# Kernel optimization log

Measured on AMD Instinct MI355X. Metric: run time of the kernel, lower is better.

Reference implementation:

```python
import math
import jax, jax.numpy as jnp
from jax import lax
import numpy as np

D_MODEL = 2048
BATCH = 8
SEQ = 2048
DEPTH = 2

HEAD_DIM = 64
BLOCK_Q = 128
EPS = 1e-6
NEG = -1e30
BIG = 1e4
N_BUCKETS = 32
MAX_DISTANCE = 128
A_HEADS = 16
A_KV_HEADS = 2
A_WINDOW = 128
B_HEADS = 16
B_KV_GROUPS = 2
CMP_BLOCK = 32
CMP_STRIDE = 16
CMP_HIDDEN = 256
SLC_BLOCK = 64
SLC_TOPK = 8
B_WINDOW = 512
N_GATES = 3
BIAS_HEADS = A_HEADS + B_HEADS
A_Q = A_HEADS * HEAD_DIM
A_KV = A_KV_HEADS * HEAD_DIM
B_Q = B_HEADS * HEAD_DIM
B_KV = B_KV_GROUPS * HEAD_DIM
EVEN_SPLITS = [A_Q, A_KV, A_KV, B_Q, B_KV, B_KV, B_KV, B_KV, B_KV, B_KV, B_HEADS * N_GATES]
EVEN_IN = sum(EVEN_SPLITS)
EVEN_OUT = A_Q + B_Q
C_HEADS = 16
Q_LORA = 768
KV_LORA = 512
NOPE_DIM = 128
ROPE_DIM = 64
V_DIM = 128
ROPE_THETA = 10000.0
ODD_IN = Q_LORA + KV_LORA + ROPE_DIM
ODD_OUT = C_HEADS * V_DIM
D_FF = 4 * D_MODEL


def rmsnorm(x, g):
    xf = x.astype(jnp.float32)
    y = xf * lax.rsqrt(jnp.mean(xf * xf, axis=-1, keepdims=True) + EPS)
    return (y * g.astype(jnp.float32)).astype(x.dtype)


def t5_bucket(dist):
    dist = jnp.maximum(dist, 0)
    max_exact = N_BUCKETS // 2
    d = jnp.maximum(dist, 1).astype(jnp.float32)
    large = max_exact + (jnp.log(d / max_exact) / math.log(MAX_DISTANCE / max_exact)
                         * (N_BUCKETS - max_exact)).astype(jnp.int32)
    large = jnp.minimum(large, N_BUCKETS - 1)
    return jnp.where(dist < max_exact, dist, large)


def softmax_f32(logits):
    return jax.nn.softmax(logits.astype(jnp.float32), axis=-1)


def band_keys(k, n_prev):
    b, s, g, d = k.shape
    nb = s // BLOCK_Q
    kb = k.reshape(b, nb, BLOCK_Q, g, d)
    kp = jnp.pad(kb, ((0, 0), (n_prev, 0), (0, 0), (0, 0), (0, 0)))
    return jnp.concatenate([kp[:, j:j + nb] for j in range(n_prev + 1)], axis=2)


def banded_gqa(q, k, v, window, bias_table, sinks=None):
    b, s, h, d = q.shape
    g = k.shape[2]
    hpg = h // g
    nb = s // BLOCK_Q
    n_prev = (window - 1 + BLOCK_Q - 1) // BLOCK_Q
    kl = (n_prev + 1) * BLOCK_Q
    kb = band_keys(k, n_prev)
    vb = band_keys(v, n_prev)
    qb = q.reshape(b, nb, BLOCK_Q, g, hpg, d)
    logits = jnp.einsum('bnqgjd,bnkgd->bngjqk', qb, kb).astype(jnp.float32) * (d ** -0.5)
    qpos = jnp.arange(nb)[:, None] * BLOCK_Q + jnp.arange(BLOCK_Q)[None]
    kpos = (jnp.arange(nb)[:, None] - n_prev) * BLOCK_Q + jnp.arange(kl)[None]
    dist = qpos[:, :, None] - kpos[:, None, :]
    valid = (dist >= 0) & (dist < window) & (kpos[:, None, :] >= 0)
    bias = bias_table[t5_bucket(dist)].astype(jnp.float32)
    bias = bias.reshape(nb, BLOCK_Q, kl, g, hpg).transpose(0, 3, 4, 1, 2)
    logits = jnp.where(valid[:, None, None], logits + bias, NEG)
    if sinks is not None:
        sink = sinks.astype(jnp.float32).reshape(g, hpg)[None, None, :, :, None, None]
        sink = jnp.broadcast_to(sink, logits.shape[:-1] + (1,))
        p = softmax_f32(jnp.concatenate([logits, sink], axis=-1))[..., :-1]
    else:
        p = softmax_f32(logits)
    out = jnp.einsum('bngjqk,bnkgd->bnqgjd', p.astype(v.dtype), vb)
    return out.reshape(b, s, h, d)


def compress_blocks(k, pos_emb, w1, w2):
    b, s, g, d = k.shape
    nc = (s - CMP_BLOCK) // CMP_STRIDE + 1
    idx = jnp.arange(nc)[:, None] * CMP_STRIDE + jnp.arange(CMP_BLOCK)[None]
    blocks = k[:, idx] + pos_emb[:, None, :]
    blocks = blocks.transpose(0, 1, 3, 2, 4).reshape(b, nc, g, CMP_BLOCK * d)
    return jax.nn.gelu(blocks @ w1) @ w2


def nsa_attention(q, kc_raw, vc_raw, ks, vs, kw, vw, gates, bias_table,
                  cmp_pos_k, cmp_pos_v, cmp_k_w1, cmp_k_w2, cmp_v_w1, cmp_v_w2):
    b, s, h, d = q.shape
    g = kc_raw.shape[2]
    hpg = h // g
    scale = d ** -0.5
    tpos = jnp.arange(s)
    kc = compress_blocks(kc_raw, cmp_pos_k, cmp_k_w1, cmp_k_w2)
    vc = compress_blocks(vc_raw, cmp_pos_v, cmp_v_w1, cmp_v_w2)
    nc = kc.shape[1]
    qg = q.reshape(b, s, g, hpg, d)
    logits = jnp.einsum('bsgjd,bcgd->bgjsc', qg, kc).astype(jnp.float32) * scale
    cend = jnp.arange(nc) * CMP_STRIDE + CMP_BLOCK - 1
    cdist = tpos[:, None] - cend[None, :]
    cbias = bias_table[t5_bucket(cdist)].astype(jnp.float32)
    cbias = cbias.reshape(s, nc, g, hpg).transpose(2, 3, 0, 1)
    logits = jnp.where(cdist >= 0, logits + cbias, NEG)
    any_visible = (tpos >= CMP_BLOCK - 1).astype(jnp.float32)[:, None]
    p_cmp = softmax_f32(logits) * any_visible
    o_cmp = jnp.einsum('bgjsc,bcgd->bsgjd', p_cmp.astype(vc.dtype), vc).reshape(b, s, h, d)
    ns = s // SLC_BLOCK
    c_start = np.arange(nc) * CMP_STRIDE
    s_start = np.arange(ns) * SLC_BLOCK
    overlap = ((c_start[:, None] <= s_start[None] + SLC_BLOCK - 1) &
               (c_start[:, None] + CMP_BLOCK - 1 >= s_start[None])).astype(np.float32)
    p_slc = jnp.einsum('bgsc,cn->bgsn', p_cmp.sum(axis=2), jnp.asarray(overlap))
    blk = jnp.arange(ns)[None, :]
    cur = tpos[:, None] // SLC_BLOCK
    forced = (blk == 0) | (blk == cur) | (blk == cur - 1)
    future = blk * SLC_BLOCK > tpos[:, None]
    score = jnp.where(future, NEG, jnp.where(forced, BIG, p_slc))
    k_eff = min(SLC_TOPK, ns)
    _, sel = lax.top_k(score, k_eff)
    kblk = ks.reshape(b, ns, SLC_BLOCK, g, d).transpose(0, 3, 1, 2, 4)
    vblk = vs.reshape(b, ns, SLC_BLOCK, g, d).transpose(0, 3, 1, 2, 4)
    bi = jnp.arange(b)[:, None, None, None]
    gi = jnp.arange(g)[None, :, None, None]
    table_g = bias_table.reshape(N_BUCKETS, g, hpg)
    nb = s // BLOCK_Q

    def slc_chunk(args):
        qc, selc, qpos = args
        kg = kblk[bi, gi, selc]
        vg = vblk[bi, gi, selc]
        lg = jnp.einsum('bqgjd,bgqkld->bgjqkl', qc, kg).astype(jnp.float32) * scale
        kpos = selc[..., None] * SLC_BLOCK + jnp.arange(SLC_BLOCK)
        dist = qpos[None, None, :, None, None] - kpos
        bias = table_g[t5_bucket(dist), gi[..., None]].astype(jnp.float32)
        bias = bias.transpose(0, 1, 5, 2, 3, 4)
        lg = jnp.where((dist >= 0)[:, :, None], lg + bias, NEG)
        shp = lg.shape
        p = softmax_f32(lg.reshape(shp[:4] + (shp[4] * shp[5],))).reshape(shp)
        return jnp.einsum('bgjqkl,bgqkld->bqgjd', p.astype(vg.dtype), vg)

    q_chunks = qg.reshape(b, nb, BLOCK_Q, g, hpg, d).transpose(1, 0, 2, 3, 4, 5)
    sel_chunks = sel.reshape(b, g, nb, BLOCK_Q, k_eff).transpose(2, 0, 1, 3, 4)
    pos_chunks = tpos.reshape(nb, BLOCK_Q)
    o_slc = lax.map(slc_chunk, (q_chunks, sel_chunks, pos_chunks))
    o_slc = o_slc.transpose(1, 0, 2, 3, 4, 5).reshape(b, s, h, d)
    o_win = banded_gqa(q, kw, vw, B_WINDOW, bias_table)
    gt = jax.nn.sigmoid(gates.astype(jnp.float32)).astype(q.dtype)
    return gt[..., 0:1] * o_cmp + gt[..., 1:2] * o_slc + gt[..., 2:3] * o_win


def even_mixer(h, w_in, sinks, rel_bias, cmp_pos_k, cmp_pos_v, cmp_k_w1, cmp_k_w2,
               cmp_v_w1, cmp_v_w2, w_out):
    b, s, _ = h.shape
    proj = h @ w_in
    cuts = [int(c) for c in np.cumsum(EVEN_SPLITS)[:-1]]
    qa, ka, va, qb, kcb, vcb, ksb, vsb, kwb, vwb, gate = jnp.split(proj, cuts, axis=-1)
    heads = lambda t, n: t.reshape(b, s, n, HEAD_DIM)
    o_a = banded_gqa(heads(qa, A_HEADS), heads(ka, A_KV_HEADS), heads(va, A_KV_HEADS),
                     A_WINDOW, rel_bias[:, :A_HEADS], sinks)
    o_b = nsa_attention(heads(qb, B_HEADS), heads(kcb, B_KV_GROUPS), heads(vcb, B_KV_GROUPS),
                        heads(ksb, B_KV_GROUPS), heads(vsb, B_KV_GROUPS),
                        heads(kwb, B_KV_GROUPS), heads(vwb, B_KV_GROUPS),
                        gate.reshape(b, s, B_HEADS, N_GATES), rel_bias[:, A_HEADS:],
                        cmp_pos_k, cmp_pos_v, cmp_k_w1, cmp_k_w2, cmp_v_w1, cmp_v_w2)
    o = jnp.concatenate([o_a.reshape(b, s, A_Q), o_b.reshape(b, s, B_Q)], axis=-1)
    return o @ w_out


def apply_rope(x, cos, sin):
    half = x.shape[-1] // 2
    x1, x2 = x[..., :half], x[..., half:]
    return jnp.concatenate([x1 * cos - x2 * sin, x2 * cos + x1 * sin], axis=-1).astype(x.dtype)


def odd_mixer(h, w_in, q_norm, w_q_up, kv_norm, w_kv_up, w_out):
    b, s, _ = h.shape
    proj = h @ w_in
    cq, ckv, k_rope = jnp.split(proj, [Q_LORA, Q_LORA + KV_LORA], axis=-1)
    q = (rmsnorm(cq, q_norm) @ w_q_up).reshape(b, s, C_HEADS, NOPE_DIM + ROPE_DIM)
    q_nope, q_rope = q[..., :NOPE_DIM], q[..., NOPE_DIM:]
    kv = (rmsnorm(ckv, kv_norm) @ w_kv_up).reshape(b, s, C_HEADS, NOPE_DIM + V_DIM)
    k_nope, v = kv[..., :NOPE_DIM], kv[..., NOPE_DIM:]
    inv = 1.0 / (ROPE_THETA ** (jnp.arange(0, ROPE_DIM, 2, dtype=jnp.float32) / ROPE_DIM))
    ang = jnp.arange(s, dtype=jnp.float32)[:, None] * inv[None]
    cos, sin = jnp.cos(ang), jnp.sin(ang)
    q_rope = apply_rope(q_rope, cos[None, :, None, :], sin[None, :, None, :])
    k_rope = apply_rope(k_rope, cos[None], sin[None])
    scale = (NOPE_DIM + ROPE_DIM) ** -0.5
    kpos = jnp.arange(s)
    nb = s // BLOCK_Q

    def att_chunk(args):
        qn, qr, qpos = args
        lg = (jnp.einsum('bqhd,bkhd->bhqk', qn, k_nope) +
              jnp.einsum('bqhr,bkr->bhqk', qr, k_rope)).astype(jnp.float32) * scale
        lg = jnp.where(kpos[None, :] <= qpos[:, None], lg, NEG)
        p = softmax_f32(lg)
        return jnp.einsum('bhqk,bkhd->bqhd', p.astype(v.dtype), v)

    qn_c = q_nope.reshape(b, nb, BLOCK_Q, C_HEADS, NOPE_DIM).transpose(1, 0, 2, 3, 4)
    qr_c = q_rope.reshape(b, nb, BLOCK_Q, C_HEADS, ROPE_DIM).transpose(1, 0, 2, 3, 4)
    o = lax.map(att_chunk, (qn_c, qr_c, kpos.reshape(nb, BLOCK_Q)))
    o = o.transpose(1, 0, 2, 3, 4).reshape(b, s, ODD_OUT)
    return o @ w_out


def sqrelu_mlp(h, w_up, w_down):
    return jnp.square(jax.nn.relu(h @ w_up)) @ w_down


def setup_inputs(seed: int = 0) -> dict:
    key = jax.random.key(seed)
    ks = iter(jax.random.split(key, 40))
    ne = (DEPTH + 1) // 2
    no = DEPTH // 2
    f32 = jnp.float32

    def nrm(shape, fan_in):
        return jax.random.normal(next(ks), shape, f32) * (fan_in ** -0.5)

    def gain(shape):
        return 1.0 + 0.02 * jax.random.normal(next(ks), shape, f32)

    def small(shape, s):
        return s * jax.random.normal(next(ks), shape, f32)

# ... rest of the reference not shown
```

## Files before the change

kernel.hip:

```cpp
#include <hip/hip_runtime.h>
#include <hip/hip_cooperative_groups.h>
#include <cstdio>
#include <cstdint>
namespace cg = cooperative_groups;

#define DI __device__ __forceinline__
#define LAS __attribute__((address_space(3)))
typedef unsigned short bf16_t;
typedef short bf16x8 __attribute__((ext_vector_type(8)));
typedef short s16x4 __attribute__((ext_vector_type(4)));
typedef float f32x4 __attribute__((ext_vector_type(4)));
typedef float f32x2 __attribute__((ext_vector_type(2)));
typedef float f32x16 __attribute__((ext_vector_type(16)));
typedef unsigned u32x4 __attribute__((ext_vector_type(4)));
typedef unsigned u32x2 __attribute__((ext_vector_type(2)));
typedef __bf16 bf16v2 __attribute__((ext_vector_type(2)));

DI unsigned pk2(float lo, float hi) { bf16v2 v = {(__bf16)lo, (__bf16)hi}; return __builtin_bit_cast(unsigned, v); }
DI int fresh_lane() { int l; asm volatile("v_mbcnt_lo_u32_b32 %0, -1, 0\n\tv_mbcnt_hi_u32_b32 %0, -1, %0" : "=v"(l)); return l; }
DI float shflx(float v, int lane, int k) { return __int_as_float(__builtin_amdgcn_ds_bpermute((lane ^ k) << 2, __float_as_int(v))); }
DI unsigned shflxu(unsigned v, int lane, int k) { return (unsigned)__builtin_amdgcn_ds_bpermute((lane ^ k) << 2, (int)v); }
DI float bflo(unsigned u) { return __uint_as_float(u << 16); }
DI float bfhi(unsigned u) { return __uint_as_float(u & 0xffff0000u); }
DI float bf2f(bf16_t v) { return __uint_as_float(((unsigned)v) << 16); }
// ... 251 lines not shown
        if constexpr (ALIGN_EPI) { if (wr == 1) PG8_BAR; }
    }
    PG8_WAIT_V(0);
    if constexpr (!ALIGN_EPI) { if (wr == 0) PG8_BAR; }
    PG8_BAR;
    if constexpr (Epi::AFTER_DRAIN) { E.fused(acc, cur, wr, wc, fr, fq, lds, wid, lane); S.done(cur); }
#undef PG8_SA
#undef PG8_SB
#undef PG8_STAGE
#undef PG8_LDA
#undef PG8_LDB
#undef PG8_MMA
#undef PG8_WAIT_V
#undef PG8_WAIT_L
#undef PG8_BAR
#undef PG8_SCHED
}
}

#define MFMA32(a, b, c) __builtin_amdgcn_mfma_f32_32x32x16_bf16((a), (b), (c), 0, 0, 0)
DI int crow(int reg, int h) { return (reg & 3) + 8 * (reg >> 2) + 4 * h; }
DI float fexp2(float x) { return __builtin_amdgcn_exp2f(x); }
DI bf16x8 pack8(const f32x16& x, int s) {
    u32x4 p; p.x = pk2(x[8 * s + 0], x[8 * s + 1]); p.y = pk2(x[8 * s + 2], x[8 * s + 3]); p.z = pk2(x[8 * s + 4], x[8 * s + 5]); p.w = pk2(x[8 * s + 6], x[8 * s + 7]);
    return __builtin_bit_cast(bf16x8, p);
}
DI bf16x8 tr_pair(LAS const unsigned char* p0, LAS const unsigned char* p1) {
    const s16x4 lo = __builtin_amdgcn_ds_read_tr16_b64_v4i16((LAS s16x4*)p0);
    const s16x4 hi = __builtin_amdgcn_ds_read_tr16_b64_v4i16((LAS s16x4*)p1);
    return __builtin_shufflevector(lo, hi, 0, 1, 2, 3, 4, 5, 6, 7);
}
template <int DQK, int KSTR> DI f32x16 st_block(const bf16x8 (&qf)[DQK / 16], LAS const unsigned char* Kt, int kb, int r, int h) {
    f32x16 s;
#pragma unroll
    for (int i = 0; i < 16; ++i) s[i] = 0.f;
    LAS const unsigned char* kp = Kt + (32 * kb + r) * KSTR + 16 * h;
#pragma unroll
    for (int kk = 0; kk < DQK / 16; ++kk) { const bf16x8 kf = *(LAS const bf16x8*)(kp + 32 * kk); s = MFMA32(kf, qf[kk], s); }
    return s;
}
template <int DV, int VSTR> DI void pv_block(f32x16 (&o)[DV / 32], const f32x16& p, LAS const unsigned char* Vt, int kb, int vlane) {
#pragma unroll
    for (int st = 0; st < 2; ++st) {
        const bf16x8 pf = pack8(p, st);
        LAS const unsigned char* vp = Vt + vlane + (32 * kb + 16 * st) * VSTR;
#pragma unroll
        for (int db = 0; db < DV / 32; ++db) { const bf16x8 vf = tr_pair(vp + 64 * db, vp + 8 * VSTR + 64 * db); o[db] = MFMA32(vf, pf, o[db]); }
    }
}
#define SCHED_FENCE() __builtin_amdgcn_sched_barrier(0)
#ifndef TC_CUT
#define TC_CUT 0
#endif
template <int DQK, int DV, int KSTR, int VSTR, int EARLYV>
DI void tile_qk(const bf16x8 (&qf)[DQK / 16], LAS const unsigned char* Kt, LAS const unsigned char* Vt, int r, int h, int vlane, f32x16& s0, f32x16& s1, bf16x8 (&vf0)[DV / 32]) {
    constexpr int NKK = DQK / 16, KC = 2, NCH = NKK / KC, NDB = DV / 32;
    static_assert(NKK % KC == 0, "chunking");
#pragma unroll
    for (int i = 0; i < 16; ++i) { s0[i] = 0.f; s1[i] = 0.f; }
    LAS const unsigned char* kp = Kt + r * KSTR + 16 * h;
    bf16x8 ka[2][KC], kb[2][KC];
#pragma unroll
    for (int kk = 0; kk < KC; ++kk) { ka[0][kk] = *(LAS const bf16x8*)(kp + 32 * kk); kb[0][kk] = *(LAS const bf16x8*)(kp + 32 * KSTR + 32 * kk); }
    LAS const unsigned char* vp = Vt + vlane;
    if (EARLYV >= 2) {
#pragma unroll
        for (int db = 0; db < NDB; ++db) vf0[db] = tr_pair(vp + 64 * db, vp + 8 * VSTR + 64 * db);
    }
#pragma unroll
    for (int c = 0; c < NCH; ++c) {
        if (c + 1 < NCH) {
#pragma unroll
            for (int kk = 0; kk < KC; ++kk) { ka[(c + 1) & 1][kk] = *(LAS const bf16x8*)(kp + 32 * ((c + 1) * KC + kk)); kb[(c + 1) & 1][kk] = *(LAS const bf16x8*)(kp + 32 * KSTR + 32 * ((c + 1) * KC + kk)); }
        }
        SCHED_FENCE();
#pragma unroll
        for (int kk = 0; kk < KC; ++kk) { s0 = MFMA32(ka[c & 1][kk], qf[c * KC + kk], s0); s1 = MFMA32(kb[c & 1][kk], qf[c * KC + kk], s1); }
        SCHED_FENCE();
    }
}
template <int DV, int VSTR, bool PLAINB, int EARLYV, class Fix>
DI void tile_sv(LAS const unsigned char* Vt, f32x16& s0, f32x16& s1, bf16x8 (&vf0)[DV / 32], f32x16 (&o)[DV / 32], float& m, float& l, int r, int h, int vlane, const Fix& fix, const bool plain, const float pb) {
    constexpr int NDB = DV / 32;
    LAS const unsigned char* vp = Vt + vlane;
    bf16x8 vf1[NDB];
    if (EARLYV < 2) {
#pragma unroll
        for (int db = 0; db < NDB; ++db) vf0[db] = tr_pair(vp + 64 * db, vp + 8 * VSTR + 64 * db);
    }
    if (EARLYV >= 1) {
#pragma unroll
        for (int db = 0; db < NDB; ++db) vf1[db] = tr_pair(vp + 16 * VSTR + 64 * db, vp + 24 * VSTR + 64 * db);
    }
    if (plain) {
        if (PLAINB) {
#pragma unroll
            for (int i = 0; i < 16; ++i) { s0[i] += pb; s1[i] += pb; }
        }
    } else {
#pragma unroll
        for (int i = 0; i < 16; ++i) s0[i] = fix(s0[i], crow(i, h));
        SCHED_FENCE();
#pragma unroll
        for (int i = 0; i < 16; ++i) s1[i] = fix(s1[i], 32 + crow(i, h));
        SCHED_FENCE();
    }
    float mx = NEGBIG;
#pragma unroll
    for (int i = 0; i < 16; ++i) mx = fmaxf(mx, fmaxf(s0[i], s1[i]));
    mx = fmaxf(mx, shflx(mx, r + 32 * h, 32));
    const float m_old = m, mn = fmaxf(m, mx), alpha = fexp2(m - mn);
    float rs = 0.f;
#pragma unroll
    for (int i = 0; i < 16; ++i) { s0[i] = fexp2(s0[i] - mn); s1[i] = fexp2(s1[i] - mn); rs += s0[i] + s1[i]; }
    rs += shflx(rs, r + 32 * h, 32);
    l = l * alpha + rs; m = mn;
    if (__any(mx > m_old)) {
#pragma unroll
        for (int db = 0; db < NDB; ++db) o[db] = o[db] * alpha;
    }
    SCHED_FENCE();
    if (EARLYV < 1) {
#pragma unroll
        for (int db = 0; db < NDB; ++db) vf1[db] = tr_pair(vp + 16 * VSTR + 64 * db, vp + 24 * VSTR + 64 * db);
    }
    {   const bf16x8 pf = pack8(s0, 0); SCHED_FENCE();
#pragma unroll
        for (int db = 0; db < NDB; ++db) o[db] = MFMA32(vf0[db], pf, o[db]);
#pragma unroll
        for (int db = 0; db < NDB; ++db) vf0[db] = tr_pair(vp + 32 * VSTR + 64 * db, vp + 40 * VSTR + 64 * db);
        SCHED_FENCE(); }
    {   const bf16x8 pf = pack8(s0, 1); SCHED_FENCE();
#pragma unroll
        for (int db = 0; db < NDB; ++db) o[db] = MFMA32(vf1[db], pf, o[db]);
#pragma unroll
        for (int db = 0; db < NDB; ++db) vf1[db] = tr_pair(vp + 48 * VSTR + 64 * db, vp + 56 * VSTR + 64 * db);
        SCHED_FENCE(); }
    {   const bf16x8 pf = pack8(s1, 0); SCHED_FENCE();
#pragma unroll
        for (int db = 0; db < NDB; ++db) o[db] = MFMA32(vf0[db], pf, o[db]);
        SCHED_FENCE(); }
    {   const bf16x8 pf = pack8(s1, 1); SCHED_FENCE();
#pragma unroll
        for (int db = 0; db < NDB; ++db) o[db] = MFMA32(vf1[db], pf, o[db]);
        SCHED_FENCE(); }
}
template <int DQK, int DV, int KSTR, int VSTR, bool PLAINB, int EARLYV, class Fix>
DI void tile_compute(const bf16x8 (&qf)[DQK / 16], LAS const unsigned char* Kt, LAS const unsigned char* Vt, f32x16 (&o)[DV / 32], float& m, float& l, int r, int h, int vlane, const Fix& fix, const bool plain, const float pb) {
    f32x16 s0, s1; bf16x8 vf0[DV / 32];
    tile_qk<DQK, DV, KSTR, VSTR, EARLYV>(qf, Kt, Vt, r, h, vlane, s0, s1, vf0);
    tile_sv<DV, VSTR, PLAINB, EARLYV>(Vt, s0, s1, vf0, o, m, l, r, h, vlane, fix, plain, pb);
}

constexpr int L0_KSTR = 144, L0_VSTR = 192, L0_KSZ = 64 * L0_KSTR, L0_BUF = L0_KSZ + 64 * L0_VSTR;
constexpr int OFIN_OFF = 2 * L0_BUF, MISC_OFF = 110592, BT_OFF = MISC_OFF, PSUM_OFF = MISC_OFF + 4096, PSLC_OFF = PSUM_OFF + 16384, SEL_OFF = PSLC_OFF + 32 * 33 * 4, SLOT_OFF = SEL_OFF + 128;
constexpr int LDS_BYTES = 139264;
static_assert(OFIN_OFF + 65536 <= MISC_OFF && SLOT_OFF + 4 <= LDS_BYTES - 16 && 8 * 16640 - 768 <= LDS_BYTES - 16, "LDS map");
struct KVSrc { const bf16_t* k; const bf16_t* v; int stride; };

template <int MODE> struct Fix0 {
    int tq, kpos0, W; LAS const float* bt; bool far, selbit; float bfar;
    DI float operator()(float s, int kl) const {
        if (MODE == 2) { const int c = kpos0 + kl, cd = tq - (16 * c + 31); const bool ok = cd >= 0 && c < 127; const int dd = cd < 0 ? 0 : (cd > 127 ? 127 : cd); return ok ? s + bt[dd] : NEGBIG; }
        const int dist = tq - (kpos0 + kl);
        const bool ok = MODE == 0 ? ((unsigned)dist < (unsigned)W) : (selbit && dist >= 0);
        float b = bfar; if (!far) { const int dd = dist < 0 ? 0 : (dist > 127 ? 127 : dist); b = bt[dd]; }
        return ok ? s + b : NEGBIG;
    }
};
struct FixPlain { float b; DI float operator()(float s, int) const { return s + b; } };
struct FixNone { DI float operator()(float s, int) const { return s; } };
DI u32x4 ldg16(const bf16_t* p) { return *(const u32x4*)p; }
template <int MODE, int EARLYV> DI void l0_run(unsigned tiles, const KVSrc src, LAS unsigned char* lds, const bf16x8 (&qf)[4], f32x16 (&o)[2], float& m, float& l,
                                   int tq, int t0, int W, unsigned selmask, LAS const float* bt, int tid, int r, int h, int vlane) {
    if (tiles == 0u) return;
    const int lrow = tid >> 3, lch = tid & 7; const unsigned goff = (unsigned)(lrow * src.stride + lch * 8) * 2u;
#define L0_LD(base, j) (*(const u32x4*)((const char*)((base) + (size_t)(64 * (j)) * src.stride) + goff))
    int jn = __builtin_ctz(tiles); tiles &= tiles - 1;
    {
        const u32x4 kreg = L0_LD(src.k, jn), vreg = L0_LD(src.v, jn);
        *(LAS u32x4*)(lds + lrow * L0_KSTR + lch * 16) = kreg; *(LAS u32x4*)(lds + L0_KSZ + lrow * L0_VSTR + lch * 16) = vreg;
    }
    __syncthreads();
    int buf = 0;
    for (;;) {
        const int j = jn; const bool more = tiles != 0u;
        u32x4 kreg, vreg;
        if (more) { jn = __builtin_ctz(tiles); tiles &= tiles - 1;
            kreg = L0_LD(src.k, jn); vreg = L0_LD(src.v, jn); }
        Fix0<MODE> fx; fx.tq = tq; fx.kpos0 = 64 * j; fx.W = W; fx.bt = bt; fx.bfar = bt[127];
        fx.far = (MODE != 2) && (t0 - (64 * j + 63) >= 113); fx.selbit = (selmask >> j) & 1u;
        LAS unsigned char* B = lds + buf * L0_BUF;
        bool plain = false;
        if (MODE == 0) plain = fx.far && (t0 + 31 - 64 * j < W);
        if (MODE == 1) plain = fx.far && __all(fx.selbit);
        tile_compute<64, 64, L0_KSTR, L0_VSTR, true, EARLYV>(qf, B, B + L0_KSZ, o, m, l, r, h, vlane, fx, plain, fx.bfar);
        if (more) { LAS unsigned char* Bn = lds + (buf ^ 1) * L0_BUF; *(LAS u32x4*)(Bn + lrow * L0_KSTR + lch * 16) = kreg; *(LAS u32x4*)(Bn + L0_KSZ + lrow * L0_VSTR + lch * 16) = vreg; }
        __syncthreads();
        if (!more) break;
        buf ^= 1;
    }
#undef L0_LD
}
DI int next_item(unsigned* ctr, LAS int* slot, int wave) {
    __syncthreads();
    if (wave == 0 && fresh_lane() == 0) *slot = (int)atomicAdd(ctr, 1u);
    __syncthreads();
    return *slot;
}
DI unsigned band_mask(int t0, int W) { const int lo = (t0 - W + 1 < 0 ? 0 : t0 - W + 1) >> 6, hi = (t0 + 31) >> 6; return (hi == 31 ? 0xffffffffu : ((1u << (hi + 1)) - 1u)) & ~((1u << lo) - 1u); }
template <int NDB> DI void store_o(const f32x16 (&o)[NDB], bf16_t* orow, int h) {
#pragma unroll
    for (int db = 0; db < NDB; ++db)
#pragma unroll
        for (int g = 0; g < 4; ++g) { u32x2 w; w.x = pk2(o[db][4 * g], o[db][4 * g + 1]); w.y = pk2(o[db][4 * g + 2], o[db][4 * g + 3]); *(u32x2*)(orow + 32 * db + 8 * g + 4 * h) = w; }
}

struct Ptrs {
    const float* in[23]; float* out; unsigned char* ws;
};
DI float sigmoidf_(float x) { return 1.0f / (1.0f + __expf(-x)); }

DI void mixerA_item(int item, unsigned char* ws, const float* sinks, LAS unsigned char* lds, int tid, int wave, int lane) {
    lane = fresh_lane(); tid = wave * 64 + lane;
    const int tt = item & 63, bg = item >> 6, b = bg >> 1, g = bg & 1, t0 = 32 * tt, hq = g * 8 + wave, r = lane & 31, h = lane >> 5, tq = t0 + r;
    const bf16_t* P0 = (const bf16_t*)(ws + WS_P0); const float* biasT = (const float*)(ws + WS_BIAS);
    LAS float* bt = (LAS float*)(lds + BT_OFF) + wave * 128; bt[lane] = biasT[hq * 128 + lane]; bt[lane + 64] = biasT[hq * 128 + lane + 64];
    const int i16 = lane & 15, vlane = ((i16 >> 2) + 4 * h) * L0_VSTR + 32 * ((lane >> 4) & 1) + 8 * (i16 & 3);
    const size_t rowb = (size_t)(b * SEQ + tq);
    bf16x8 qf[4];
#pragma unroll
    for (int kk = 0; kk < 4; ++kk) qf[kk] = __builtin_bit_cast(bf16x8, ldg16(P0 + rowb * EINP + hq * 64 + 16 * kk + 8 * h));
    f32x16 o[2];
#pragma unroll
    for (int i = 0; i < 16; ++i) { o[0][i] = 0.f; o[1][i] = 0.f; }
    float m = sinks[hq] * LOG2E, l = 1.0f;
    KVSrc src; src.k = P0 + (size_t)b * SEQ * EINP + 1024 + g * 64; src.v = P0 + (size_t)b * SEQ * EINP + 1152 + g * 64; src.stride = EINP;
    l0_run<0, 2>(band_mask(t0, 128), src, lds, qf, o, m, l, tq, t0, 128, 0u, bt, tid, r, h, vlane);
    const float inv = 1.0f / l; o[0] = o[0] * inv; o[1] = o[1] * inv;
    store_o<2>(o, (bf16_t*)(ws + WS_OB0) + rowb * DM + hq * 64, h);
}

DI void mixerB_item(int item, unsigned char* ws, LAS unsigned char* lds, int tid, int wave, int lane) {
    lane = fresh_lane(); tid = wave * 64 + lane;
    const int tt = 63 - (item >> 4), bg = item & 15, b = bg >> 1, g = bg & 1, t0 = 32 * tt, hq = g * 8 + wave, r = lane & 31, h = lane >> 5, tq = t0 + r;
    const bf16_t* P0 = (const bf16_t*)(ws + WS_P0); const float* biasT = (const float*)(ws + WS_BIAS);
    LAS float* bt = (LAS float*)(lds + BT_OFF) + wave * 128; bt[lane] = biasT[(16 + hq) * 128 + lane]; bt[lane + 64] = biasT[(16 + hq) * 128 + lane + 64];
    LAS unsigned* psum = (LAS unsigned*)(lds + PSUM_OFF); LAS unsigned* pslc = (LAS unsigned*)(lds + PSLC_OFF); LAS unsigned* sel = (LAS unsigned*)(lds + SEL_OFF);
    for (int i = tid; i < 4096; i += NTHR) psum[i] = 0u;
    const int i16 = lane & 15, vlane = ((i16 >> 2) + 4 * h) * L0_VSTR + 32 * ((lane >> 4) & 1) + 8 * (i16 & 3);
    const size_t rowb = (size_t)(b * SEQ + tq);
    bf16x8 qf[4];
#pragma unroll
    for (int kk = 0; kk < 4; ++kk) qf[kk] = __builtin_bit_cast(bf16x8, ldg16(P0 + rowb * EINP + 1280 + hq * 64 + 16 * kk + 8 * h));
    const bf16_t* gp = P0 + rowb * EINP + 3072 + hq * 3;
    f32x16 o[2];
    LAS float* OF = (LAS float*)(lds + OFIN_OFF) + tid;
    {
        const bf16_t* KC = (const bf16_t*)(ws + WS_KC); const bf16_t* VC = (const bf16_t*)(ws + WS_VC);
        const int lrow = tid >> 3, lch = tid & 7;
#pragma unroll
        for (int jt = 0; jt < 2; ++jt) {
            const size_t off = ((size_t)(b * 128 + 64 * jt + lrow) * 2 + g) * 64 + lch * 8;
            LAS unsigned char* B = lds + jt * L0_BUF;
            *(LAS u32x4*)(B + lrow * L0_KSTR + lch * 16) = ldg16(KC + off); *(LAS u32x4*)(B + L0_KSZ + lrow * L0_VSTR + lch * 16) = ldg16(VC + off);
        }
        __syncthreads();
#pragma unroll
        for (int i = 0; i < 16; ++i) { o[0][i] = 0.f; o[1][i] = 0.f; }
        float m = NEGBIG, l = 0.f;
        Fix0<2> fx; fx.tq = tq; fx.W = 0; fx.bt = bt; fx.far = false; fx.selbit = false; fx.bfar = 0.f;
        fx.kpos0 = 0;  tile_compute<64, 64, L0_KSTR, L0_VSTR, false, 0>(qf, lds, lds + L0_KSZ, o, m, l, r, h, vlane, fx, false, 0.f);
        fx.kpos0 = 64; tile_compute<64, 64, L0_KSTR, L0_VSTR, false, 0>(qf, lds + L0_BUF, lds + L0_BUF + L0_KSZ, o, m, l, r, h, vlane, fx, false, 0.f);
        const float inv = (tq >= 31 ? 1.0f : 0.0f) / l;
#pragma unroll 1
        for (int q = 0; q < 4; ++q) {
            f32x16 s = st_block<64, L0_KSTR>(qf, lds + (q >> 1) * L0_BUF, q & 1, r, h);
            fx.kpos0 = 64 * (q >> 1);
            LAS unsigned* pr = psum + r * 128 + 32 * q + 4 * h;
#pragma unroll
            for (int i = 0; i < 16; ++i) { const float p = fexp2(fx(s[i], 32 * (q & 1) + crow(i, h)) - m) * inv;
                __hip_atomic_fetch_add(pr + (i & 3) + 8 * (i >> 2), (unsigned)(p * 268435456.0f + 0.5f), __ATOMIC_RELAXED, __HIP_MEMORY_SCOPE_WORKGROUP); }
        }
        o[0] = o[0] * inv; o[1] = o[1] * inv;
        const float g0 = sigmoidf_(bf2f(gp[0]));
#pragma unroll
        for (int i = 0; i < 16; ++i) { OF[i * NTHR] = o[0][i] * g0; OF[(16 + i) * NTHR] = o[1][i] * g0; }
        asm volatile("" ::: "memory");
    }
    __syncthreads();
    {
        const int tok = tid >> 4, nn = tid & 15;
#pragma unroll
        for (int e = 0; e < 2; ++e) { const int n = nn + 16 * e; const int c0 = (4 * n - 1 < 0) ? 0 : 4 * n - 1, c1 = (4 * n + 3 > 126) ? 126 : 4 * n + 3; unsigned v = 0u;
            for (int c = c0; c <= c1; ++c) v += psum[tok * 128 + c];
            pslc[tok * 33 + n] = v; }
        __syncthreads();
        const int t = t0 + tok, cur = t >> 6, quota = 8 - (cur == 0 ? 1 : (cur == 1 ? 2 : 3));
        bool sb[2];
#pragma unroll
        for (int e = 0; e < 2; ++e) { const int n = nn + 16 * e;
            const bool forced = (n == 0) || (n == cur) || (n == cur - 1), cand = (n >= 1) && (n <= cur - 2);
            const unsigned v = pslc[tok * 33 + n]; int rank = 0;
            _Pragma("unroll 1") for (int n2 = 1; n2 <= cur - 2; ++n2) { const unsigned v2 = pslc[tok * 33 + n2]; rank += (v2 > v || (v2 == v && n2 < n)) ? 1 : 0; }
            sb[e] = forced || (cand && rank < quota); }
        const unsigned long long b0 = __ballot(sb[0]), b1 = __ballot(sb[1]);
        const int k = (lane >> 4);
        if (nn == 0) sel[tok] = (unsigned)((b0 >> (16 * k)) & 0xffffull) | ((unsigned)((b1 >> (16 * k)) & 0xffffull) << 16);
        __syncthreads();
    }
    const unsigned selm = sel[r];
    unsigned U = selm;
#pragma unroll
    for (int d = 1; d < 32; d <<= 1) U |= shflxu(U, lane, d);
    U = (unsigned)__builtin_amdgcn_readfirstlane((int)U);
    const size_t bbase = (size_t)b * SEQ * EINP;
    {
#pragma unroll
        for (int i = 0; i < 16; ++i) { o[0][i] = 0.f; o[1][i] = 0.f; }
        float m = NEGBIG, l = 0.f;
        KVSrc src; src.k = P0 + bbase + 2560 + g * 64; src.v = P0 + bbase + 2688 + g * 64; src.stride = EINP;
        l0_run<1, 0>(U, src, lds, qf, o, m, l, tq, t0, 0, selm, bt, tid, r, h, vlane);
        const float sc = sigmoidf_(bf2f(gp[1])) / l;
#pragma unroll
        for (int i = 0; i < 16; ++i) { OF[i * NTHR] += o[0][i] * sc; OF[(16 + i) * NTHR] += o[1][i] * sc; }
        asm volatile("" ::: "memory");
    }
    {
#pragma unroll
        for (int i = 0; i < 16; ++i) { o[0][i] = 0.f; o[1][i] = 0.f; }
        float m = NEGBIG, l = 0.f;
        KVSrc src; src.k = P0 + bbase + 2816 + g * 64; src.v = P0 + bbase + 2944 + g * 64; src.stride = EINP;
        l0_run<0, 0>(band_mask(t0, 512), src, lds, qf, o, m, l, tq, t0, 512, 0u, bt, tid, r, h, vlane);
        const float sc = sigmoidf_(bf2f(gp[2])) / l;
#pragma unroll
        for (int i = 0; i < 16; ++i) { o[0][i] = OF[i * NTHR] + o[0][i] * sc; o[1][i] = OF[(16 + i) * NTHR] + o[1][i] * sc; }
    }
    store_o<2>(o, (bf16_t*)(ws + WS_OB0) + rowb * DM + 1024 + hq * 64, h);
}

DI float gelu_tanh(float x) { const float u = 0.7978845608028654f * (x + 0.044715f * x * x * x); return 0.5f * x * (1.0f + tanhf(u)); }
DI void compress_item(int item, unsigned char* ws, const float* pos_k, const float* pos_v, LAS unsigned char* lds, int tid, int wave, int lane) {
    lane = fresh_lane(); tid = wave * 64 + lane;
    const int kv = item >> 6, rb = item & 63, r = lane & 31, h = lane >> 5;
    const bf16_t* P0 = (const bf16_t*)(ws + WS_P0);
    const float* pos = kv ? pos_v : pos_k;
    const bf16_t* w1t = (const bf16_t*)(ws + (kv ? WS_CW1V : WS_CW1K)); const bf16_t* w2t = (const bf16_t*)(ws + (kv ? WS_CW2V : WS_CW2K));
    bf16_t* dst = (bf16_t*)(ws + (kv ? WS_VC : WS_KC));
    int rho = 32 * rb + r; if (rho > 2031) rho = 2031;
    const int b = rho / 254, rem = rho % 254, c = rem >> 1, g = rem & 1;
    const bf16_t* src = P0 + (size_t)(b * SEQ + 16 * c) * EINP + (kv ? 2432 : 2304) + g * 64 + 8 * h;
    const bf16_t* wrow = w1t + (size_t)(32 * wave + r) * 2048 + 8 * h;
    const float* prow = pos + 8 * h;
    f32x16 acc;
#pragma unroll
    for (int i = 0; i < 16; ++i) acc[i] = 0.f;
#pragma unroll 4
    for (int kk = 0; kk < 128; ++kk) {
        const int l = kk >> 2, d = 16 * (kk & 3);
        const u32x4 a = ldg16(src + (size_t)l * EINP + d); const f32x4 p0 = *(const f32x4*)(prow + l * 64 + d), p1 = *(const f32x4*)(prow + l * 64 + d + 4);
        u32x4 aa; aa.x = pk2(bflo(a.x) + p0[0], bfhi(a.x) + p0[1]); aa.y = pk2(bflo(a.y) + p0[2], bfhi(a.y) + p0[3]);
        aa.z = pk2(bflo(a.z) + p1[0], bfhi(a.z) + p1[1]); aa.w = pk2(bflo(a.w) + p1[2], bfhi(a.w) + p1[3]);
        const bf16x8 bf = __builtin_bit_cast(bf16x8, ldg16(wrow + 16 * kk));
        acc = MFMA32(__builtin_bit_cast(bf16x8, aa), bf, acc);
    }
    LAS bf16_t* Hs = (LAS bf16_t*)lds;
#pragma unroll
    for (int i = 0; i < 16; ++i) { const float v = gelu_tanh(acc[i]); Hs[crow(i, h) * 264 + 32 * wave + r] = (bf16_t)(pk2(v, 0.f) & 0xffffu); }
    __syncthreads();
    if (wave < 2) {
        f32x16 a2;
#pragma unroll
        for (int i = 0; i < 16; ++i) a2[i] = 0.f;
#pragma unroll
        for (int kk = 0; kk < 16; ++kk) {
            const bf16x8 af = *(LAS const bf16x8*)(Hs + r * 264 + 16 * kk + 8 * h);
            const bf16x8 bf = __builtin_bit_cast(bf16x8, ldg16(w2t + (size_t)(32 * wave + r) * 256 + 16 * kk + 8 * h));
            a2 = MFMA32(af, bf, a2);
        }
#pragma unroll
        for (int i = 0; i < 16; ++i) { const int rr = 32 * rb + crow(i, h);
            if (rr < 2032) { const int b2 = rr / 254, rem2 = rr % 254; dst[((size_t)(b2 * 128 + (rem2 >> 1)) * 2 + (rem2 & 1)) * 64 + 32 * wave + r] = (bf16_t)(pk2(a2[i], 0.f) & 0xffffu); } }
    }
    __syncthreads();
}

constexpr int C_KSTR = 400, C_VSTR = 320, C_KSZ = 64 * C_KSTR, C_BUF = C_KSZ + 64 * C_VSTR;
struct FixC { int tq, kpos0; DI float operator()(float s, int kl) const { return (kpos0 + kl) <= tq ? s : NEGBIG; } };
template <int VAR> DI void mla_item(int item, unsigned char* ws, LAS unsigned char* lds, int tid, int wave, int lane) {
    lane = fresh_lane(); tid = wave * 64 + lane;
    const int qb = 7 - (item >> 7), bh = item & 127, b = bh >> 4, hh = bh & 15, r = lane & 31, h = lane >> 5, tq = qb * 256 + 32 * wave + r;
    const bf16_t* Q1 = (const bf16_t*)(ws + WS_Q1); const bf16_t* KV1 = (const bf16_t*)(ws + WS_KV1); const bf16_t* KR = (const bf16_t*)(ws + WS_KR);
    const int i16 = lane & 15, vlane = ((i16 >> 2) + 4 * h) * C_VSTR + 32 * ((lane >> 4) & 1) + 8 * (i16 & 3);
    const size_t rowb = (size_t)(b * SEQ + tq);
    bf16x8 qf[12];
#pragma unroll
    for (int kk = 0; kk < 12; ++kk) qf[kk] = __builtin_bit_cast(bf16x8, ldg16(Q1 + rowb * QUP + hh * 192 + 16 * kk + 8 * h));
    f32x16 o[4];
#pragma unroll
    for (int d = 0; d < 4; ++d)
#pragma unroll
        for (int i = 0; i < 16; ++i) o[d][i] = 0.f;
    float m = NEGBIG, l = 0.f;
    const int ntile = 4 * qb + 4;
    const bf16_t* kvb = KV1 + (size_t)b * SEQ * KVUP + hh * 256; const bf16_t* krb = KR + (size_t)b * SEQ * 64;
    const int vrow0 = tid >> 4, vch = tid & 15, rrow = tid >> 3, rch = tid & 7;
    const unsigned kvoff = (unsigned)(vrow0 * KVUP + vch * 8) * 2u, kroff = (unsigned)(rrow * 64 + rch * 8) * 2u;
    u32x4 kreg[3], vreg[2];
#define MLA_LOAD(j) do { const char* tb_ = (const char*)(kvb + (size_t)(64 * (j)) * KVUP); const char* rb_ = (const char*)(krb + (size_t)(64 * (j)) * 64); \
        kreg[0] = *(const u32x4*)(tb_ + kvoff); kreg[1] = *(const u32x4*)(tb_ + kvoff + 32u * KVUP * 2u); kreg[2] = *(const u32x4*)(rb_ + kroff); \
        vreg[0] = *(const u32x4*)(tb_ + kvoff + 256u); vreg[1] = *(const u32x4*)(tb_ + kvoff + 32u * KVUP * 2u + 256u); } while (0)
#define MLA_STORE(B) do { *(LAS u32x4*)((B) + vrow0 * C_KSTR + vch * 16) = kreg[0]; *(LAS u32x4*)((B) + (vrow0 + 32) * C_KSTR + vch * 16) = kreg[1]; *(LAS u32x4*)((B) + rrow * C_KSTR + 256 + rch * 16) = kreg[2]; \
        *(LAS u32x4*)((B) + C_KSZ + vrow0 * C_VSTR + vch * 16) = vreg[0]; *(LAS u32x4*)((B) + C_KSZ + (vrow0 + 32) * C_VSTR + vch * 16) = vreg[1]; } while (0)
    MLA_LOAD(0); MLA_STORE(lds);
    __syncthreads();
    const int tqmax = qb * 256 + 32 * wave + 31;
    for (int j = 0; j < ntile; ++j) {
        const bool more = (j + 1 < ntile);
        if (more) MLA_LOAD(j + 1);
        LAS unsigned char* B = lds + (j & 1) * C_BUF;
        if (64 * j <= tqmax) {
            FixC fx; fx.tq = tq; fx.kpos0 = 64 * j;
            tile_compute<192, 128, C_KSTR, C_VSTR, false, 1>(qf, B, B + C_KSZ, o, m, l, r, h, vlane, fx, 64 * j + 63 <= tqmax - 31  , 0.f);
        }
        if (more) { LAS unsigned char* Bn = lds + ((j + 1) & 1) * C_BUF; MLA_STORE(Bn); }
        __syncthreads();
    }
#undef MLA_LOAD
#undef MLA_STORE
    const float inv = 1.0f / l;
#pragma unroll
    for (int d = 0; d < 4; ++d) o[d] = o[d] * inv;
    store_o<4>(o, (bf16_t*)(ws + WS_OB1) + rowb * DM + hh * 128, h);
}

DI float wave_sum(float v, int lane) {
#pragma unroll
    for (int o = 1; o < 64; o <<= 1) v += shflx(v, lane, o);
    return v;
}
DI void wt_item(const float* W, int K, int N, int nblk, bf16_t* WT, const float* gk, int mode, LAS float* scr, int item, int lane) {
    const int kb = item / nblk, nb = item % nblk, k0 = 64 * kb, n0 = 64 * nb;
    const int lr = lane >> 4, lc = 4 * (lane & 15);
    const bool cvalid = (n0 + lc) < N;
    const float* wp = W + (size_t)(k0 + lr) * N + n0 + lc;
    f32x4 v[16];
#pragma unroll
    for (int r = 0; r < 16; ++r) v[r] = cvalid ? *(const f32x4*)(wp + (size_t)(4 * r) * N) : (f32x4){0.f, 0.f, 0.f, 0.f};
    if (gk) {
#pragma unroll
        for (int r = 0; r < 16; ++r) v[r] = v[r] * gk[k0 + 4 * r + lr];
    }
#pragma unroll
    for (int r = 0; r < 16; ++r) { LAS float* q = scr + (4 * r + lr) * 65 + lc; q[0] = v[r][0]; q[1] = v[r][1]; q[2] = v[r][2]; q[3] = v[r][3]; }
    const int nl = lane >> 3, c = lane & 7;
#pragma unroll
    for (int i = 0; i < 8; ++i) {
        const int ln = 8 * i + nl, n = n0 + ln; int srcl = ln; float scale = 1.0f;
        if (mode == 1) { if (n < 1024 || (n >= 1280 && n < 2304)) scale = 0.125f * LOG2E; }
        else if (mode == 2) { if (n >= 1280 && n < 1344) srcl = (ln >> 1) + 32 * (ln & 1); }
        else if (mode == 3) { if ((n % 192) >= 128) srcl = (ln >> 1) + 32 * (ln & 1); scale = 0.07216878364870322f * LOG2E; }
        const LAS float* sp = scr + (8 * c) * 65 + srcl;
        u32x4 o; o.x = pk2(sp[0 * 65] * scale, sp[1 * 65] * scale); o.y = pk2(sp[2 * 65] * scale, sp[3 * 65] * scale);
        o.z = pk2(sp[4 * 65] * scale, sp[5 * 65] * scale); o.w = pk2(sp[6 * 65] * scale, sp[7 * 65] * scale);
        *(u32x4*)(WT + (size_t)n * K + k0 + 8 * c) = o;
    }
}
#define WT_JOB(W_, K_, N_, NPAD_, DST_, GK_, MODE_) do { const int nblk_ = (NPAD_) / 64, cnt_ = ((K_) / 64) * nblk_; int first_ = (gw - wt_base) % ngw; if (first_ < 0) first_ += ngw; \
    for (int it_ = first_; it_ < cnt_; it_ += ngw) wt_item((W_), (K_), (N_), nblk_, (bf16_t*)(ws + (DST_)), (GK_), (MODE_), scr, it_, lane); wt_base = (wt_base + cnt_) % ngw; } while (0)
DI int t5_bucket(int d) {
    if (d < 16) return d;
    const int v = 16 + (int)(logf((float)d / 16.0f) / 2.0794415416798357f * 16.0f);
    return v > 31 ? 31 : v;
}

#define CAS __attribute__((address_space(4)))
DI const float* inp(int i) { const CAS char* ka = (const CAS char*)__builtin_amdgcn_kernarg_segment_ptr(); asm volatile("" : "+s"(ka)); return ((const float* const CAS*)ka)[i]; }
DI unsigned xcc_id() { return (unsigned)__builtin_amdgcn_s_getreg((3 << 11) | 20) & 7u; }
#ifndef REP_P0
#define REP_P0 0
#endif
#ifndef REP_A
#define REP_A 0
#endif
#ifndef REP_B
#define REP_B 0
#endif
#ifndef REP_C
#define REP_C 0
#endif
#ifndef REP_UP
#define REP_UP 0
#endif
#ifndef EN_PRO
#define EN_PRO 1
#endif
#ifndef EN_GEMM
#define EN_GEMM 1
#endif
#ifndef EN_A
#define EN_A 1
#endif
#ifndef EN_B
#define EN_B 1
#endif
#ifndef EN_C
#define EN_C 1
#endif
#define XB_TMO      128
#define XB_XCNT(j)  (256  + 64 * (j))
#define XB_XSUB(j)  (1280 + 64 * (j))
#define XB_XGEN(j)  (2304 + 64 * (j))
#define XB_TOP      3328
#define XB_TOPGEN   3392
#define XCD_BAR_WORDS 3456
#define XB_SPIN_CAP (1u << 18)

__device__ __forceinline__ unsigned xb_ld(unsigned* p)              { return __hip_atomic_load(p, __ATOMIC_RELAXED, __HIP_MEMORY_SCOPE_AGENT); }
__device__ __forceinline__ unsigned xb_add(unsigned* p, unsigned v) { return __hip_atomic_fetch_add(p, v, __ATOMIC_RELAXED, __HIP_MEMORY_SCOPE_AGENT); }
__device__ __forceinline__ unsigned xb_xcc_id() { return (unsigned)__builtin_amdgcn_s_getreg((3 << 11) | 20) & 0xFu; }
#define XB_SPIN(cond, bar) do { unsigned _sp = 0; while (cond) { __builtin_amdgcn_s_sleep(1); \
    if ((++_sp & 255u) == 0u) { if (xb_ld(&(bar)[XB_TMO])) break; if (_sp > XB_SPIN_CAP) { atomicAdd(&(bar)[XB_TMO], 1u); break; } } } } while (0)
// ... 248 lines not shown
```

Measured before the change: 3.691 ms.

## Unify tile compute with double-buffered V loads and batch weight-transpose loads

Merges tile_qk and tile_sv into one tile_compute. The per-kernel EARLYV prefetch variants are replaced by a uniform loop that double-buffers the V transposed-pair loads one step ahead of each PV MFMA group, and the masking fix-up is fused into a single loop. The weight-transpose job now issues the global loads for two items before writing either to LDS, so more memory loads are in flight per wave at the cost of extra registers. It also adds TC_CUT/VAR experimental cut paths, which are disabled by default, and removes two compiler memory barriers.

```diff
diff --git a/kernel.hip b/kernel.hip
--- a/kernel.hip
+++ b/kernel.hip
@@ -327,21 +327,17 @@
 #ifndef TC_CUT
 #define TC_CUT 0
 #endif
-template <int DQK, int DV, int KSTR, int VSTR, int EARLYV>
-DI void tile_qk(const bf16x8 (&qf)[DQK / 16], LAS const unsigned char* Kt, LAS const unsigned char* Vt, int r, int h, int vlane, f32x16& s0, f32x16& s1, bf16x8 (&vf0)[DV / 32]) {
+template <int DQK, int DV, int KSTR, int VSTR, bool PLAINB, class Fix, bool CUTOK = false>
+DI void tile_compute(const bf16x8 (&qf)[DQK / 16], LAS const unsigned char* Kt, LAS const unsigned char* Vt, f32x16 (&o)[DV / 32], float& m, float& l, int r, int h, int vlane, const Fix& fix, const bool plain, const float pb) {
     constexpr int NKK = DQK / 16, KC = 2, NCH = NKK / KC, NDB = DV / 32;
     static_assert(NKK % KC == 0, "chunking");
+    f32x16 s0, s1;
 #pragma unroll
     for (int i = 0; i < 16; ++i) { s0[i] = 0.f; s1[i] = 0.f; }
     LAS const unsigned char* kp = Kt + r * KSTR + 16 * h;
     bf16x8 ka[2][KC], kb[2][KC];
 #pragma unroll
     for (int kk = 0; kk < KC; ++kk) { ka[0][kk] = *(LAS const bf16x8*)(kp + 32 * kk); kb[0][kk] = *(LAS const bf16x8*)(kp + 32 * KSTR + 32 * kk); }
-    LAS const unsigned char* vp = Vt + vlane;
-    if (EARLYV >= 2) {
-#pragma unroll
-        for (int db = 0; db < NDB; ++db) vf0[db] = tr_pair(vp + 64 * db, vp + 8 * VSTR + 64 * db);
-    }
 #pragma unroll
     for (int c = 0; c < NCH; ++c) {
         if (c + 1 < NCH) {
@@ -353,20 +349,11 @@
         for (int kk = 0; kk < KC; ++kk) { s0 = MFMA32(ka[c & 1][kk], qf[c * KC + kk], s0); s1 = MFMA32(kb[c & 1][kk], qf[c * KC + kk], s1); }
         SCHED_FENCE();
     }
-}
-template <int DV, int VSTR, bool PLAINB, int EARLYV, class Fix>
-DI void tile_sv(LAS const unsigned char* Vt, f32x16& s0, f32x16& s1, bf16x8 (&vf0)[DV / 32], f32x16 (&o)[DV / 32], float& m, float& l, int r, int h, int vlane, const Fix& fix, const bool plain, const float pb) {
-    constexpr int NDB = DV / 32;
+    if (TC_CUT == 1 && CUTOK) { o[0] = o[0] + s0 + s1; return; }
+    bf16x8 vf[2][NDB];
     LAS const unsigned char* vp = Vt + vlane;
-    bf16x8 vf1[NDB];
-    if (EARLYV < 2) {
-#pragma unroll
-        for (int db = 0; db < NDB; ++db) vf0[db] = tr_pair(vp + 64 * db, vp + 8 * VSTR + 64 * db);
-    }
-    if (EARLYV >= 1) {
-#pragma unroll
-        for (int db = 0; db < NDB; ++db) vf1[db] = tr_pair(vp + 16 * VSTR + 64 * db, vp + 24 * VSTR + 64 * db);
-    }
+#pragma unroll
+    for (int db = 0; db < NDB; ++db) vf[0][db] = tr_pair(vp + 64 * db, vp + 8 * VSTR + 64 * db);
     if (plain) {
         if (PLAINB) {
 #pragma unroll
@@ -374,11 +361,7 @@
         }
     } else {
 #pragma unroll
-        for (int i = 0; i < 16; ++i) s0[i] = fix(s0[i], crow(i, h));
-        SCHED_FENCE();
-#pragma unroll
-        for (int i = 0; i < 16; ++i) s1[i] = fix(s1[i], 32 + crow(i, h));
-        SCHED_FENCE();
+        for (int i = 0; i < 16; ++i) { s0[i] = fix(s0[i], crow(i, h)); s1[i] = fix(s1[i], 32 + crow(i, h)); }
     }
     float mx = NEGBIG;
 #pragma unroll
@@ -390,41 +373,25 @@
     for (int i = 0; i < 16; ++i) { s0[i] = fexp2(s0[i] - mn); s1[i] = fexp2(s1[i] - mn); rs += s0[i] + s1[i]; }
     rs += shflx(rs, r + 32 * h, 32);
     l = l * alpha + rs; m = mn;
+    if (TC_CUT == 2 && CUTOK) { o[0] = o[0] + s0 + s1; return; }
     if (__any(mx > m_old)) {
 #pragma unroll
         for (int db = 0; db < NDB; ++db) o[db] = o[db] * alpha;
     }
     SCHED_FENCE();
-    if (EARLYV < 1) {
-#pragma unroll
-        for (int db = 0; db < NDB; ++db) vf1[db] = tr_pair(vp + 16 * VSTR + 64 * db, vp + 24 * VSTR + 64 * db);
-    }
-    {   const bf16x8 pf = pack8(s0, 0); SCHED_FENCE();
-#pragma unroll
-        for (int db = 0; db < NDB; ++db) o[db] = MFMA32(vf0[db], pf, o[db]);
-#pragma unroll
-        for (int db = 0; db < NDB; ++db) vf0[db] = tr_pair(vp + 32 * VSTR + 64 * db, vp + 40 * VSTR + 64 * db);
-        SCHED_FENCE(); }
-    {   const bf16x8 pf = pack8(s0, 1); SCHED_FENCE();
-#pragma unroll
-        for (int db = 0; db < NDB; ++db) o[db] = MFMA32(vf1[db], pf, o[db]);
-#pragma unroll
-        for (int db = 0; db < NDB; ++db) vf1[db] = tr_pair(vp + 48 * VSTR + 64 * db, vp + 56 * VSTR + 64 * db);
-        SCHED_FENCE(); }
-    {   const bf16x8 pf = pack8(s1, 0); SCHED_FENCE();
-#pragma unroll
-        for (int db = 0; db < NDB; ++db) o[db] = MFMA32(vf0[db], pf, o[db]);
-        SCHED_FENCE(); }
-    {   const bf16x8 pf = pack8(s1, 1); SCHED_FENCE();
-#pragma unroll
-        for (int db = 0; db < NDB; ++db) o[db] = MFMA32(vf1[db], pf, o[db]);
-        SCHED_FENCE(); }
-}
-template <int DQK, int DV, int KSTR, int VSTR, bool PLAINB, int EARLYV, class Fix>
-DI void tile_compute(const bf16x8 (&qf)[DQK / 16], LAS const unsigned char* Kt, LAS const unsigned char* Vt, f32x16 (&o)[DV / 32], float& m, float& l, int r, int h, int vlane, const Fix& fix, const bool plain, const float pb) {
-    f32x16 s0, s1; bf16x8 vf0[DV / 32];
-    tile_qk<DQK, DV, KSTR, VSTR, EARLYV>(qf, Kt, Vt, r, h, vlane, s0, s1, vf0);
-    tile_sv<DV, VSTR, PLAINB, EARLYV>(Vt, s0, s1, vf0, o, m, l, r, h, vlane, fix, plain, pb);
+#pragma unroll
+    for (int step = 0; step < 4; ++step) {
+        if (step < 3) {
+            LAS const unsigned char* vq = vp + (16 * (step + 1)) * VSTR;
+#pragma unroll
+            for (int db = 0; db < NDB; ++db) vf[(step + 1) & 1][db] = tr_pair(vq + 64 * db, vq + 8 * VSTR + 64 * db);
+        }
+        const bf16x8 pf = pack8((step >> 1) ? s1 : s0, step & 1);
+        SCHED_FENCE();
+#pragma unroll
+        for (int db = 0; db < NDB; ++db) o[db] = MFMA32(vf[step & 1][db], pf, o[db]);
+        SCHED_FENCE();
+    }
 }
 
 constexpr int L0_KSTR = 144, L0_VSTR = 192, L0_KSZ = 64 * L0_KSTR, L0_BUF = L0_KSZ + 64 * L0_VSTR;
@@ -446,7 +413,7 @@
 struct FixPlain { float b; DI float operator()(float s, int) const { return s + b; } };
 struct FixNone { DI float operator()(float s, int) const { return s; } };
 DI u32x4 ldg16(const bf16_t* p) { return *(const u32x4*)p; }
-template <int MODE, int EARLYV> DI void l0_run(unsigned tiles, const KVSrc src, LAS unsigned char* lds, const bf16x8 (&qf)[4], f32x16 (&o)[2], float& m, float& l,
+template <int MODE> DI void l0_run(unsigned tiles, const KVSrc src, LAS unsigned char* lds, const bf16x8 (&qf)[4], f32x16 (&o)[2], float& m, float& l,
                                    int tq, int t0, int W, unsigned selmask, LAS const float* bt, int tid, int r, int h, int vlane) {
     if (tiles == 0u) return;
     const int lrow = tid >> 3, lch = tid & 7; const unsigned goff = (unsigned)(lrow * src.stride + lch * 8) * 2u;
@@ -469,7 +436,7 @@
         bool plain = false;
         if (MODE == 0) plain = fx.far && (t0 + 31 - 64 * j < W);
         if (MODE == 1) plain = fx.far && __all(fx.selbit);
-        tile_compute<64, 64, L0_KSTR, L0_VSTR, true, EARLYV>(qf, B, B + L0_KSZ, o, m, l, r, h, vlane, fx, plain, fx.bfar);
+        tile_compute<64, 64, L0_KSTR, L0_VSTR, true>(qf, B, B + L0_KSZ, o, m, l, r, h, vlane, fx, plain, fx.bfar);
         if (more) { LAS unsigned char* Bn = lds + (buf ^ 1) * L0_BUF; *(LAS u32x4*)(Bn + lrow * L0_KSTR + lch * 16) = kreg; *(LAS u32x4*)(Bn + L0_KSZ + lrow * L0_VSTR + lch * 16) = vreg; }
         __syncthreads();
         if (!more) break;
@@ -511,7 +478,7 @@
     for (int i = 0; i < 16; ++i) { o[0][i] = 0.f; o[1][i] = 0.f; }
     float m = sinks[hq] * LOG2E, l = 1.0f;
     KVSrc src; src.k = P0 + (size_t)b * SEQ * EINP + 1024 + g * 64; src.v = P0 + (size_t)b * SEQ * EINP + 1152 + g * 64; src.stride = EINP;
-    l0_run<0, 2>(band_mask(t0, 128), src, lds, qf, o, m, l, tq, t0, 128, 0u, bt, tid, r, h, vlane);
+    l0_run<0>(band_mask(t0, 128), src, lds, qf, o, m, l, tq, t0, 128, 0u, bt, tid, r, h, vlane);
     const float inv = 1.0f / l; o[0] = o[0] * inv; o[1] = o[1] * inv;
     store_o<2>(o, (bf16_t*)(ws + WS_OB0) + rowb * DM + hq * 64, h);
 }
@@ -545,8 +512,8 @@
         for (int i = 0; i < 16; ++i) { o[0][i] = 0.f; o[1][i] = 0.f; }
         float m = NEGBIG, l = 0.f;
         Fix0<2> fx; fx.tq = tq; fx.W = 0; fx.bt = bt; fx.far = false; fx.selbit = false; fx.bfar = 0.f;
-        fx.kpos0 = 0;  tile_compute<64, 64, L0_KSTR, L0_VSTR, false, 0>(qf, lds, lds + L0_KSZ, o, m, l, r, h, vlane, fx, false, 0.f);
-        fx.kpos0 = 64; tile_compute<64, 64, L0_KSTR, L0_VSTR, false, 0>(qf, lds + L0_BUF, lds + L0_BUF + L0_KSZ, o, m, l, r, h, vlane, fx, false, 0.f);
+        fx.kpos0 = 0;  tile_compute<64, 64, L0_KSTR, L0_VSTR, false>(qf, lds, lds + L0_KSZ, o, m, l, r, h, vlane, fx, false, 0.f);
+        fx.kpos0 = 64; tile_compute<64, 64, L0_KSTR, L0_VSTR, false>(qf, lds + L0_BUF, lds + L0_BUF + L0_KSZ, o, m, l, r, h, vlane, fx, false, 0.f);
         const float inv = (tq >= 31 ? 1.0f : 0.0f) / l;
 #pragma unroll 1
         for (int q = 0; q < 4; ++q) {
@@ -561,7 +528,6 @@
         const float g0 = sigmoidf_(bf2f(gp[0]));
 #pragma unroll
         for (int i = 0; i < 16; ++i) { OF[i * NTHR] = o[0][i] * g0; OF[(16 + i) * NTHR] = o[1][i] * g0; }
-        asm volatile("" ::: "memory");
     }
     __syncthreads();
     {
@@ -595,18 +561,17 @@
         for (int i = 0; i < 16; ++i) { o[0][i] = 0.f; o[1][i] = 0.f; }
         float m = NEGBIG, l = 0.f;
         KVSrc src; src.k = P0 + bbase + 2560 + g * 64; src.v = P0 + bbase + 2688 + g * 64; src.stride = EINP;
-        l0_run<1, 0>(U, src, lds, qf, o, m, l, tq, t0, 0, selm, bt, tid, r, h, vlane);
+        l0_run<1>(U, src, lds, qf, o, m, l, tq, t0, 0, selm, bt, tid, r, h, vlane);
         const float sc = sigmoidf_(bf2f(gp[1])) / l;
 #pragma unroll
         for (int i = 0; i < 16; ++i) { OF[i * NTHR] += o[0][i] * sc; OF[(16 + i) * NTHR] += o[1][i] * sc; }
-        asm volatile("" ::: "memory");
     }
     {
 #pragma unroll
         for (int i = 0; i < 16; ++i) { o[0][i] = 0.f; o[1][i] = 0.f; }
         float m = NEGBIG, l = 0.f;
         KVSrc src; src.k = P0 + bbase + 2816 + g * 64; src.v = P0 + bbase + 2944 + g * 64; src.stride = EINP;
-        l0_run<0, 0>(band_mask(t0, 512), src, lds, qf, o, m, l, tq, t0, 512, 0u, bt, tid, r, h, vlane);
+        l0_run<0>(band_mask(t0, 512), src, lds, qf, o, m, l, tq, t0, 512, 0u, bt, tid, r, h, vlane);
         const float sc = sigmoidf_(bf2f(gp[2])) / l;
 #pragma unroll
         for (int i = 0; i < 16; ++i) { o[0][i] = OF[i * NTHR] + o[0][i] * sc; o[1][i] = OF[(16 + i) * NTHR] + o[1][i] * sc; }
@@ -692,13 +657,13 @@
     const int tqmax = qb * 256 + 32 * wave + 31;
     for (int j = 0; j < ntile; ++j) {
         const bool more = (j + 1 < ntile);
-        if (more) MLA_LOAD(j + 1);
+        if (more && VAR != 2) MLA_LOAD(j + 1);
         LAS unsigned char* B = lds + (j & 1) * C_BUF;
-        if (64 * j <= tqmax) {
+        if (VAR != 1 && 64 * j <= tqmax) {
             FixC fx; fx.tq = tq; fx.kpos0 = 64 * j;
-            tile_compute<192, 128, C_KSTR, C_VSTR, false, 1>(qf, B, B + C_KSZ, o, m, l, r, h, vlane, fx, 64 * j + 63 <= tqmax - 31  , 0.f);
-        }
-        if (more) { LAS unsigned char* Bn = lds + ((j + 1) & 1) * C_BUF; MLA_STORE(Bn); }
+            tile_compute<192, 128, C_KSTR, C_VSTR, false, FixC, (VAR == 2)>(qf, B, B + C_KSZ, o, m, l, r, h, vlane, fx, 64 * j + 63 <= tqmax - 31  , 0.f);
+        }
+        if (more && VAR != 2) { LAS unsigned char* Bn = lds + ((j + 1) & 1) * C_BUF; MLA_STORE(Bn); }
         __syncthreads();
     }
 #undef MLA_LOAD
@@ -714,18 +679,21 @@
     for (int o = 1; o < 64; o <<= 1) v += shflx(v, lane, o);
     return v;
 }
-DI void wt_item(const float* W, int K, int N, int nblk, bf16_t* WT, const float* gk, int mode, LAS float* scr, int item, int lane) {
+DI void wt_load(const float* W, int K, int N, int nblk, const float* gk, int item, int lane, f32x4 (&v)[16]) {
     const int kb = item / nblk, nb = item % nblk, k0 = 64 * kb, n0 = 64 * nb;
     const int lr = lane >> 4, lc = 4 * (lane & 15);
     const bool cvalid = (n0 + lc) < N;
     const float* wp = W + (size_t)(k0 + lr) * N + n0 + lc;
-    f32x4 v[16];
 #pragma unroll
     for (int r = 0; r < 16; ++r) v[r] = cvalid ? *(const f32x4*)(wp + (size_t)(4 * r) * N) : (f32x4){0.f, 0.f, 0.f, 0.f};
     if (gk) {
 #pragma unroll
         for (int r = 0; r < 16; ++r) v[r] = v[r] * gk[k0 + 4 * r + lr];
     }
+}
+DI void wt_finish(int K, int nblk, bf16_t* WT, int mode, LAS float* scr, int item, int lane, const f32x4 (&v)[16]) {
+    const int kb = item / nblk, nb = item % nblk, k0 = 64 * kb, n0 = 64 * nb;
+    const int lr = lane >> 4, lc = 4 * (lane & 15);
 #pragma unroll
     for (int r = 0; r < 16; ++r) { LAS float* q = scr + (4 * r + lr) * 65 + lc; q[0] = v[r][0]; q[1] = v[r][1]; q[2] = v[r][2]; q[3] = v[r][3]; }
     const int nl = lane >> 3, c = lane & 7;
@@ -742,7 +710,10 @@
     }
 }
 #define WT_JOB(W_, K_, N_, NPAD_, DST_, GK_, MODE_) do { const int nblk_ = (NPAD_) / 64, cnt_ = ((K_) / 64) * nblk_; int first_ = (gw - wt_base) % ngw; if (first_ < 0) first_ += ngw; \
-    for (int it_ = first_; it_ < cnt_; it_ += ngw) wt_item((W_), (K_), (N_), nblk_, (bf16_t*)(ws + (DST_)), (GK_), (MODE_), scr, it_, lane); wt_base = (wt_base + cnt_) % ngw; } while (0)
+    for (int it_ = first_; it_ < cnt_; it_ += 2 * ngw) { f32x4 va_[16], vb_[16]; const bool two_ = it_ + ngw < cnt_;   \
+        wt_load((W_), (K_), (N_), nblk_, (GK_), it_, lane, va_); if (two_) wt_load((W_), (K_), (N_), nblk_, (GK_), it_ + ngw, lane, vb_); \
+        wt_finish((K_), nblk_, (bf16_t*)(ws + (DST_)), (MODE_), scr, it_, lane, va_); if (two_) wt_finish((K_), nblk_, (bf16_t*)(ws + (DST_)), (MODE_), scr, it_ + ngw, lane, vb_); } \
+    wt_base = (wt_base + cnt_) % ngw; } while (0)
 DI int t5_bucket(int d) {
     if (d < 16) return d;
     const int v = 16 + (int)(logf((float)d / 16.0f) / 2.0794415416798357f * 16.0f);
```

Result: no change. 3.686 ms (median of 2 runs) (-0.1%).
